# Optimization experiments

Hardware: AMD Instinct MI355X
Metric: run time of the kernel (lower is better)

Reference implementation:

```python
import jax
import jax.numpy as jnp
from jax import lax
import numpy as np

D_MODEL = 1024
BATCH = 4
SEQ = 8192
DEPTH = 4

HEAD_DIM = 64
N_HEADS = D_MODEL // HEAD_DIM
D_INNER = N_HEADS * HEAD_DIM
N_MIXERS = 4
ROPE_THETA = 500000.0
ROT_DIM = HEAD_DIM // 4
Q_BLOCK = 128
LN_EPS = 1e-5
DN_ALPHA = (2.0 * DEPTH) ** 0.25
DN_BETA = (8.0 * DEPTH) ** -0.25
MOBA_BLOCK = 256
MOBA_TOPK = 3
MOBA_Q_CHUNK = 16
SWA_WINDOW = 128
SWA_KV_HEADS = 4
DILATED_GROUPS = ((128, 1), (512, 4), (2048, 16))

SB_IN = 4 * D_INNER
MOBA_IN = 4 * D_INNER
SWA_IN = 2 * D_INNER + 2 * SWA_KV_HEADS * HEAD_DIM
DIL_IN = (3 * len(DILATED_GROUPS) + 1) * D_INNER


def layer_norm(x, g, b):
    xf = x.astype(jnp.float32)
    mu = jnp.mean(xf, axis=-1, keepdims=True)
    var = jnp.mean(jnp.square(xf - mu), axis=-1, keepdims=True)
    return ((xf - mu) * lax.rsqrt(var + LN_EPS) * g + b).astype(x.dtype)


def split_cols(p, sizes):
    idx = [int(c) for c in np.cumsum(sizes)[:-1]]
    return jnp.split(p, idx, axis=-1)


def rope_tables(seq_len):
    pos = jnp.arange(seq_len, dtype=jnp.float32)
    inv = ROPE_THETA ** (-jnp.arange(0, ROT_DIM, 2, dtype=jnp.float32) / ROT_DIM)
    ang = pos[:, None] * inv[None, :]
    return jnp.cos(ang)[:, None, :], jnp.sin(ang)[:, None, :]


def partial_rope(x, cos, sin):
    half = ROT_DIM // 2
    x1 = x[..., :half].astype(jnp.float32)
    x2 = x[..., half:ROT_DIM].astype(jnp.float32)
    r1 = (x1 * cos - x2 * sin).astype(x.dtype)
    r2 = (x2 * cos + x1 * sin).astype(x.dtype)
    return jnp.concatenate([r1, r2, x[..., ROT_DIM:]], axis=-1)


def stick_breaking_attn(q, k, v):
    B, S, H, Dh = q.shape
    nb = S // Q_BLOCK
    scale = Dh ** -0.5
    qb = q.reshape(B, nb, Q_BLOCK, H, Dh).transpose(1, 0, 3, 2, 4)
    kt = k.transpose(0, 2, 1, 3)
    vt = v.transpose(0, 2, 1, 3)
    kpos = jnp.arange(S)

    def one_block(args):
        qi, bi = args
        tpos = bi * Q_BLOCK + jnp.arange(Q_BLOCK)
        before = kpos[None, :] < tpos[:, None]
        z = jnp.einsum('bhqd,bhsd->bhqs', qi, kt).astype(jnp.float32) * scale
        log_1m = jnp.where(before, jax.nn.log_sigmoid(-z), 0.0)
        between = lax.cumsum(log_1m, axis=3, reverse=True) - log_1m
        log_a = jnp.where(before, jax.nn.log_sigmoid(z) + between, -jnp.inf)
        return jnp.einsum('bhqs,bhsd->bhqd', jnp.exp(log_a).astype(vt.dtype), vt)

    out = lax.map(one_block, (qb, jnp.arange(nb)))
    return out.transpose(1, 0, 3, 2, 4).reshape(B, S, H, Dh)


def moba_attn(q, k, v):
    B, S, H, Dh = q.shape
    scale = Dh ** -0.5
    nkb = -(-S // MOBA_BLOCK)
    pad = nkb * MOBA_BLOCK - S
    qt = q.transpose(0, 2, 1, 3)
    kp = jnp.pad(k.transpose(0, 2, 1, 3), ((0, 0), (0, 0), (0, pad), (0, 0)))
    vp = jnp.pad(v.transpose(0, 2, 1, 3), ((0, 0), (0, 0), (0, pad), (0, 0)))
    kblk = kp.reshape(B, H, nkb, MOBA_BLOCK, Dh)
    vblk = vp.reshape(B, H, nkb, MOBA_BLOCK, Dh)
    k_mean = jnp.mean(kblk.astype(jnp.float32), axis=3)
    gate = jnp.einsum('bhsd,bhnd->bhsn', qt.astype(jnp.float32), k_mean)
    q_blk = jnp.arange(S) // MOBA_BLOCK
    fully_past = jnp.arange(nkb)[None, :] < q_blk[:, None]
    gate = jnp.where(fully_past, gate, -jnp.inf)
    topk = min(MOBA_TOPK, nkb)
    _, sel = lax.top_k(gate, topk)
    sel_ok = sel < q_blk[:, None]

    C = MOBA_Q_CHUNK
    nc = S // C
    n_sel = topk * MOBA_BLOCK
    q_c = qt.reshape(B, H, nc, C, Dh).transpose(2, 0, 1, 3, 4)
    sel_c = sel.reshape(B, H, nc, C, topk).transpose(2, 0, 1, 3, 4)
    ok_c = sel_ok.reshape(B, H, nc, C, topk).transpose(2, 0, 1, 3, 4)
    b_idx = jnp.arange(B)[:, None, None, None]
    h_idx = jnp.arange(H)[None, :, None, None]

    def one_chunk(args):
        qc, selc, okc, ci = args
        t = ci * C + jnp.arange(C)
        k_sel = kblk[b_idx, h_idx, selc]
        v_sel = vblk[b_idx, h_idx, selc]
        own = (ci * C) // MOBA_BLOCK * MOBA_BLOCK
        k_own = lax.dynamic_slice_in_dim(kp, own, MOBA_BLOCK, axis=2)
        v_own = lax.dynamic_slice_in_dim(vp, own, MOBA_BLOCK, axis=2)
        s_sel = jnp.einsum('bhqd,bhqnkd->bhqnk', qc, k_sel).astype(jnp.float32) * scale
        s_sel = jnp.where(okc[..., None], s_sel, -jnp.inf).reshape(B, H, C, n_sel)
        s_own = jnp.einsum('bhqd,bhkd->bhqk', qc, k_own).astype(jnp.float32) * scale
        s_own = jnp.where((own + jnp.arange(MOBA_BLOCK))[None, :] <= t[:, None], s_own, -jnp.inf)
        p = jax.nn.softmax(jnp.concatenate([s_sel, s_own], axis=-1), axis=-1).astype(v.dtype)
        o = jnp.einsum('bhqnk,bhqnkd->bhqd', p[..., :n_sel].reshape(B, H, C, topk, MOBA_BLOCK), v_sel)
        return o + jnp.einsum('bhqk,bhkd->bhqd', p[..., n_sel:], v_own)

    out = lax.map(one_chunk, (q_c, sel_c, ok_c, jnp.arange(nc)))
    return out.transpose(1, 0, 3, 2, 4).reshape(B, S, H, Dh)


def banded_attn(q, k, v, max_back, sink_logits=None):
    N, L, H, Dh = q.shape
    G = k.shape[2]
    R = H // G
    scale = Dh ** -0.5
    nb = -(-L // Q_BLOCK)
    Lp = nb * Q_BLOCK
    n_prev = -(-max_back // Q_BLOCK)
    span = (n_prev + 1) * Q_BLOCK
    qb = jnp.pad(q, ((0, 0), (0, Lp - L), (0, 0), (0, 0))).reshape(N, nb, Q_BLOCK, G, R, Dh)
    kv_pad = ((0, 0), (n_prev * Q_BLOCK, Lp - L), (0, 0), (0, 0))
    kp = jnp.pad(k, kv_pad)
    vp = jnp.pad(v, kv_pad)

    def band(t):
        return jnp.concatenate(
            [t[:, j * Q_BLOCK:j * Q_BLOCK + Lp].reshape(N, nb, Q_BLOCK, G, Dh) for j in range(n_prev + 1)],
            axis=2)

    kb = band(kp)
    vb = band(vp)
    s = jnp.einsum('nbqgrd,nbkgd->nbgrqk', qb, kb).astype(jnp.float32) * scale
    rel = jnp.arange(span) - n_prev * Q_BLOCK
    dist = jnp.arange(Q_BLOCK)[:, None] - rel[None, :]
    key_pos = (jnp.arange(nb) * Q_BLOCK)[:, None] + rel[None, :]
    valid = ((dist >= 0) & (dist <= max_back))[None] & (key_pos >= 0)[:, None, :]
    s = jnp.where(valid[None, :, None, None], s, -jnp.inf)
    m = jnp.max(s, axis=-1, keepdims=True)
    if sink_logits is not None:
        sink = sink_logits.astype(jnp.float32).reshape(1, 1, G, R, 1, 1)
        m = jnp.maximum(m, sink)
    e = jnp.exp(s - m)
    den = jnp.sum(e, axis=-1, keepdims=True)
    if sink_logits is not None:
        den = den + jnp.exp(sink - m)
    o = jnp.einsum('nbgrqk,nbkgd->nbqgrd', (e / den).astype(v.dtype), vb)
    lse = (m + jnp.log(den))[..., 0]
    o = o.reshape(N, Lp, H, Dh)[:, :L]
    lse = lse.transpose(0, 1, 4, 2, 3).reshape(N, Lp, H)[:, :L]
    return o, lse


def dilated_attn(q, k, v, window, dilation):
    B, S, H, Dh = q.shape
    L = S // dilation

    def to_streams(t):
        return t.reshape(B, L, dilation, H, Dh).transpose(0, 2, 1, 3, 4).reshape(B * dilation, L, H, Dh)

    o, lse = banded_attn(to_streams(q), to_streams(k), to_streams(v), window // dilation)
    o = o.reshape(B, dilation, L, H, Dh).transpose(0, 2, 1, 3, 4).reshape(B, S, H, Dh)
    lse = lse.reshape(B, dilation, L, H).transpose(0, 2, 1, 3).reshape(B, S, H)
    return o, lse


def stick_breaking_branch(h, w_in):
    B, S, _ = h.shape
    q, k, v, z = split_cols(h @ w_in, (D_INNER, D_INNER, D_INNER, D_INNER))
    shp = (B, S, N_HEADS, HEAD_DIM)
    y = stick_breaking_attn(q.reshape(shp), k.reshape(shp), v.reshape(shp))
    return y.reshape(B, S, D_INNER), z


def moba_branch(h, w_in, cos, sin):
    B, S, _ = h.shape
    q, k, v, z = split_cols(h @ w_in, (D_INNER, D_INNER, D_INNER, D_INNER))
    shp = (B, S, N_HEADS, HEAD_DIM)
    q = partial_rope(q.reshape(shp), cos, sin)
    k = partial_rope(k.reshape(shp), cos, sin)
    y = moba_attn(q, k, v.reshape(shp))
    return y.reshape(B, S, D_INNER), z


def swa_branch(h, w_in, sinks, cos, sin):
    B, S, _ = h.shape
    kvw = SWA_KV_HEADS * HEAD_DIM
    q, k, v, z = split_cols(h @ w_in, (D_INNER, kvw, kvw, D_INNER))
    q = partial_rope(q.reshape(B, S, N_HEADS, HEAD_DIM), cos, sin)
    k = partial_rope(k.reshape(B, S, SWA_KV_HEADS, HEAD_DIM), cos, sin)
    v = v.reshape(B, S, SWA_KV_HEADS, HEAD_DIM)
    y, _ = banded_attn(q, k, v, SWA_WINDOW - 1, sinks)
    return y.reshape(B, S, D_INNER), z


def dilated_branch(h, w_in, cos, sin):
    B, S, _ = h.shape
    n_g = len(DILATED_GROUPS)
    parts = split_cols(h @ w_in, (D_INNER,) * (3 * n_g + 1))
    z = parts[-1]
    shp = (B, S, N_HEADS, HEAD_DIM)
    outs = []
    lses = []
    for g, (window, dil) in enumerate(DILATED_GROUPS):
        q = partial_rope(parts[3 * g].reshape(shp), cos, sin)
        k = partial_rope(parts[3 * g + 1].reshape(shp), cos, sin)
        v = parts[3 * g + 2].reshape(shp)
        o, lse = dilated_attn(q, k, v, window, dil)
        outs.append(o)
        lses.append(lse)
    wts = jax.nn.softmax(jnp.stack(lses), axis=0)
    o_all = jnp.stack(outs)
    y = jnp.einsum('gbsh,gbshd->bshd', wts.astype(o_all.dtype), o_all)
    return y.reshape(B, S, D_INNER), z


def setup_inputs(seed: int = 0) -> dict:
    key = jax.random.key(seed)
    ks = jax.random.split(key, 20)

    def w(k, fan_in, fan_out, scale=1.0):
        return jax.random.normal(k, (fan_in, fan_out), jnp.float32) * (scale * fan_in ** -0.5)

    def gain(k):
        return 1.0 + 0.02 * jax.random.normal(k, (D_MODEL,), jnp.float32)

    def bias(k):
        return 0.02 * jax.random.normal(k, (D_MODEL,), jnp.float32)

    return {
        'x': jax.random.normal(ks[0], (BATCH, SEQ, D_MODEL), jnp.float32),
        'sb_w_in': w(ks[1], D_MODEL, SB_IN),
        'sb_w_out': w(ks[2], D_INNER, D_MODEL, DN_BETA),
        'ln0_g': gain(ks[3]),
        'ln0_b': bias(ks[4]),
        'moba_w_in': w(ks[5], D_MODEL, MOBA_IN),
        'moba_w_out': w(ks[6], D_INNER, D_MODEL, DN_BETA),
        'ln1_g': gain(ks[7]),
        'ln1_b': bias(ks[8]),
        'swa_w_in': w(ks[9], D_MODEL, SWA_IN),
# ... rest of the reference not shown
```

## Files before the change

### kernel.hip

```cpp
#include <hip/hip_runtime.h>
#include <hip/hip_cooperative_groups.h>
#include <cstdio>
#include <cstdint>
#include <cmath>
namespace cg = cooperative_groups;
namespace pg8 {
#define PG8_LAS __attribute__((address_space(3)))
typedef unsigned short bf16_t;
typedef short bf16x8 __attribute__((ext_vector_type(8)));
typedef float f32x4 __attribute__((ext_vector_type(4)));
typedef unsigned u32x4 __attribute__((ext_vector_type(4)));
constexpr int BM = 256, BK = 64, HALF = 128, HTB = HALF * BK * 2  , STAGE_BYTES = 8 * HTB, NXCD = 8, WGM = 8;

__host__ __device__ __forceinline__ int lds_byte(int r, int c) { const int st = (r >> 4) * 2 + (c >> 5), rr = r & 15, cc = c & 31, ob = rr * 64 + cc * 2; return st * 1024 + (ob ^ (((ob >> 9) & 1) << 5)); }
__host__ __device__ __forceinline__ void stage_rc(int b, int& R, int& C) { const int st = b / 1024, sb = b % 1024, swz = sb ^ (((sb >> 9) & 1) << 5); R = (st >> 1) * 16 + swz / 64; C = (st & 1) * 32 + (swz % 64) / 2; }
__host__ __device__ __forceinline__ int perm32(int rho) { const int n = rho >> 4, i = rho & 15; return 8 * (i >> 2) + 4 * n + (i & 3); }

struct Unit { int pm, pn; };
struct Gemm { const bf16_t* A; const bf16_t* Bt; int M, N, K; };

struct StaticOrder {
    int nM, nN, nwg, G, c;
    __host__ __device__ void init(int M, int N, int G_, int c_) { nM = M / BM; nN = N / BM; nwg = nM * nN; G = G_; c = c_; }
    __host__ __device__ bool next(int i, Unit& u) const {
        const long L = (long)i * G + c; if (L >= nwg) return false;
        int wgid = (int)L; { const int q = nwg / NXCD, r = nwg % NXCD, xcd = wgid % NXCD, off = wgid / NXCD; wgid = (xcd < r ? xcd * (q + 1) : r * (q + 1) + (xcd - r) * q) + off; }
        const int nig = WGM * nN, gid = wgid / nig, fm = gid * WGM, gsz = (nM - fm) < WGM ? (nM - fm) : WGM;
        u.pm = fm + ((wgid % nig) % gsz); u.pn = (wgid % nig) / gsz; return true;
    }
    __device__ __forceinline__ void a_ready(const Unit&) const {}
    __device__ __forceinline__ void done(const Unit&) const {}
};

__device__ __forceinline__ unsigned cvt_pk_bf16(float lo, float hi) { unsigned r; asm volatile("v_cvt_pk_bf16_f32 %0, %1, %2" : "=v"(r) : "v"(lo), "v"(hi)); return r; }
struct EpiIn {
    static constexpr bool PERM = true, AFTER_DRAIN = false;
    bf16_t* O; int ldc; int layer; const float* rope;
    __device__ __forceinline__ void operator()(const f32x4 (&acc)[2][2][4][2], const Unit& u, int wr, int wc, int fr, int fq) const {
        const int colt = u.pn * BM;
        int kind;
        if (layer == 0) { const int part = colt >> 10; kind = part == 0 ? 3 : (part == 3 ? 4 : 0); }
        else if (layer == 1) { const int part = colt >> 10; kind = part == 0 ? 2 : (part == 1 ? 1 : (part == 3 ? 4 : 0)); }
        else if (layer == 2) { kind = colt < 1024 ? 2 : (colt == 1024 ? 1 : (colt == 1280 ? 0 : 4)); }
        else { const int part = colt >> 10; const int t3 = part % 3; kind = part == 9 ? 4 : (t3 == 0 ? 2 : (t3 == 1 ? 1 : 0)); }
        const bool rope_on = (kind == 1 || kind == 2) && ((wc & 1) == 0);
        const float sc = kind == 2 ? 0.125f * 1.4426950408889634f : (kind == 3 ? 0.125f : 1.0f);
        const int row0 = u.pm * BM + wr * 64 + fr, col0 = colt + wc * 32 + 8 * fq;
#pragma unroll
        for (int ai = 0; ai < 2; ++ai)
#pragma unroll
            for (int m = 0; m < 4; ++m) {
                const int row = row0 + ai * HALF + m * 16;
                f32x4 c0 = {1.f, 1.f, 1.f, 1.f}, c1 = c0, s0 = {0.f, 0.f, 0.f, 0.f}, s1 = s0;
                if (rope_on) { const float* rp = rope + (size_t)(row & 8191) * 16; c0 = *(const f32x4*)rp; c1 = *(const f32x4*)(rp + 4); s0 = *(const f32x4*)(rp + 8); s1 = *(const f32x4*)(rp + 12);
                    if (fq == 0) { s0 = -s0; s1 = -s1; } if (fq >= 2) { c0 = (f32x4){1.f, 1.f, 1.f, 1.f}; c1 = c0; s0 = (f32x4){0.f, 0.f, 0.f, 0.f}; s1 = s0; } }
                bf16_t* rowp = O + (size_t)row * ldc + col0;
#pragma unroll
                for (int bj = 0; bj < 2; ++bj) {
                    f32x4 v0 = acc[ai][bj][m][0], v1 = acc[ai][bj][m][1];
                    if (rope_on) {
                        f32x4 o0, o1;
#pragma unroll
                        for (int e = 0; e < 4; ++e) { o0[e] = __shfl_xor(v0[e], 16); o1[e] = __shfl_xor(v1[e], 16); }
                        v0 = v0 * c0 + o0 * s0; v1 = v1 * c1 + o1 * s1;
                    }
                    v0 = v0 * sc; v1 = v1 * sc;
                    if (kind == 4) {
#pragma unroll
                        for (int e = 0; e < 4; ++e) { v0[e] = v0[e] * __builtin_amdgcn_rcpf(1.f + __builtin_amdgcn_exp2f(-1.4426950408889634f * v0[e])); v1[e] = v1[e] * __builtin_amdgcn_rcpf(1.f + __builtin_amdgcn_exp2f(-1.4426950408889634f * v1[e])); }
                    }
                    u32x4 w; w.x = cvt_pk_bf16(v0[0], v0[1]); w.y = cvt_pk_bf16(v0[2], v0[3]); w.z = cvt_pk_bf16(v1[0], v1[1]); w.w = cvt_pk_bf16(v1[2], v1[3]);
                    *(u32x4*)(rowp + bj * HALF) = w;
                }
            }
    }
};
struct EpiOut {
    static constexpr bool PERM = false, AFTER_DRAIN = false;
    const float* X; float* T; float alpha;
    __device__ __forceinline__ void operator()(const f32x4 (&acc)[2][2][4][2], const Unit& u, int wr, int wc, int fr, int fq) const {
        const int row0 = u.pm * BM + wr * 64 + fr, col0 = u.pn * BM + wc * 32 + 4 * fq;
#pragma unroll
        for (int ai = 0; ai < 2; ++ai)
#pragma unroll
            for (int m = 0; m < 4; ++m) {
                const size_t ro = (size_t)(row0 + ai * HALF + m * 16) * 1024 + col0;
#pragma unroll
                for (int bj = 0; bj < 2; ++bj)
#pragma unroll
                    for (int n = 0; n < 2; ++n) { const size_t o = ro + bj * HALF + 16 * n; const f32x4 x = *(const f32x4*)(X + o); *(f32x4*)(T + o) = x * alpha + acc[ai][bj][m][n]; }
            }
    }
};
template <class Epi, class Sched, bool ALIGN_EPI = false, bool SP2 = false>
__device__ __forceinline__ void gemm_phase(PG8_LAS unsigned char* lds, const Gemm g, const Sched& S, const Epi& E) {
    int tid_ = threadIdx.x; asm volatile("" : "+v"(tid_));
    const int tid = tid_, wid = __builtin_amdgcn_readfirstlane(tid >> 6), lane = tid & 63, wr = wid >> 2, wc = wid & 3, fr = lane & 15, fq = lane >> 4;
    const int K = g.K, nt = K / BK;
    unsigned voffA[2], voffB[2];
#pragma unroll
    for (int i = 0; i < 2; ++i) { int R, C; stage_rc(tid * 16 + i * 8192, R, C); const int Rb = Epi::PERM ? ((R & ~31) + perm32(R & 31)) : R;
        voffA[i] = (unsigned)(R * K + C) * 2u; voffB[i] = (unsigned)(Rb * K + C) * 2u; }
    const size_t kstep = (size_t)(BK * 2);
    const size_t hstep = (size_t)HALF * K * 2;
    const size_t tstep = 2 * hstep;
// ... 198 lines not shown
    const bf16x8 pf = pack_p(p0, p1);
#pragma unroll
    for (int dt = 0; dt < 4; ++dt) { o[dt] = o[dt] * al; o[dt] = MFMA16(vf[dt], pf, o[dt]); }
}
__device__ __forceinline__ void store_gated(const f32x4 (&o)[4], float inv, const bf16_t* zrow, bf16_t* yrow, int g) {
#pragma unroll
    for (int dt = 0; dt < 4; ++dt) { const u32x2 zz = *(const u32x2*)(zrow + 16 * dt + 4 * g);
        u32x2 w; w.x = pk2(o[dt][0] * inv * bflo(zz.x), o[dt][1] * inv * bfhi(zz.x)); w.y = pk2(o[dt][2] * inv * bflo(zz.y), o[dt][3] * inv * bfhi(zz.y));
        *(u32x2*)(yrow + 16 * dt + 4 * g) = w; }
}

__device__ __forceinline__ void sb_unit(const bf16_t* QKV, bf16_t* YG, int b, int h, int t0, LAS char* vst, int lane) {
    constexpr int ld = 4096;
    const int g = lane >> 4, ql = lane & 15;
    const bf16_t* Qh = QKV + h * 64; const bf16_t* Kh = QKV + 1024 + h * 64; const bf16_t* Vh = QKV + 2048 + h * 64; const bf16_t* Zh = QKV + 3072 + h * 64;
    const int rb = b * SEQ;
    bf16x8 qf[NQ][2]; f32x4 o[NQ][4]; float carry[NQ];
#pragma unroll
    for (int nq = 0; nq < NQ; ++nq) { const bf16_t* qp = Qh + (size_t)(rb + t0 + 16 * nq + ql) * ld + 8 * g; qf[nq][0] = ldg8(qp); qf[nq][1] = ldg8(qp + 32); carry[nq] = 0.f;
#pragma unroll
        for (int dt = 0; dt < 4; ++dt) o[nq][dt] = (f32x4){0.f, 0.f, 0.f, 0.f}; }
    bf16x8 kfn[2][2]; u32x4 vrn[4];
    { const int kb = t0 + QW - 32; int vt[4];
#pragma unroll
      for (int i = 0; i < 4; ++i) vt[i] = rb + kb + (lane >> 3) + 8 * i;
      load_kfrag(kfn, Kh, ld, rb + kb + ql, rb + kb + 16 + ql, g); load_vraw(vrn, Vh, ld, vt, lane); }
    for (int kb = t0 + QW - 32; kb >= 0; kb -= 32) {
        bf16x8 kf[2][2]; bf16x8 vf[4];
#pragma unroll
        for (int a = 0; a < 2; ++a)
#pragma unroll
            for (int c = 0; c < 2; ++c) kf[a][c] = kfn[a][c];
        stage_v(vst, vrn, lane);
        if (kb >= 32) { const int kn = kb - 32; int vt[4];
#pragma unroll
            for (int i = 0; i < 4; ++i) vt[i] = rb + kn + (lane >> 3) + 8 * i;
            load_kfrag(kfn, Kh, ld, rb + kn + ql, rb + kn + 16 + ql, g); load_vraw(vrn, Vh, ld, vt, lane); }
        read_vfrag(vf, vst, lane);
        bool alldone = true;
#pragma unroll
        for (int nq = 0; nq < NQ; ++nq) {
            const int t = t0 + 16 * nq + ql;
            if (kb >= t0 + 16 * nq + 16) continue;
            f32x4 z[2]; qk_tiles(z[0], z[1], kf, qf[nq]);
            f32x4 L[2], lb[2]; bool valid[2][4];
#pragma unroll
            for (int T = 0; T < 2; ++T)
#pragma unroll
                for (int e = 0; e < 4; ++e) { const float zz = z[T][e]; const int key = kb + 16 * T + 4 * g + e; valid[T][e] = key < t;
                    const float sp = fmaxf(zz, 0.f) + LN2F * flog2(1.f + fexp2(-LOG2E * fabsf(zz)));
                    L[T][e] = valid[T][e] ? -sp : 0.f; lb[T][e] = zz - sp; }
            float ex[2][4], G[2], TT[2];
#pragma unroll
            for (int T = 0; T < 2; ++T) { ex[T][3] = 0.f; ex[T][2] = L[T][3]; ex[T][1] = L[T][3] + L[T][2]; ex[T][0] = ex[T][1] + L[T][1]; const float tot = ex[T][0] + L[T][0];
                const float a1 = __shfl_down(tot, 16), a2 = __shfl_down(tot, 32), a3 = __shfl_down(tot, 48);
                G[T] = (g < 3 ? a1 : 0.f) + (g < 2 ? a2 : 0.f) + (g < 1 ? a3 : 0.f);
                TT[T] = __shfl(G[T] + tot, ql); }
            f32x4 p[2];
#pragma unroll
            for (int e = 0; e < 4; ++e) { const float b1 = carry[nq] + G[1] + ex[1][e], b0 = carry[nq] + TT[1] + G[0] + ex[0][e];
                p[1][e] = valid[1][e] ? fexp2(LOG2E * (lb[1][e] + b1)) : 0.f; p[0][e] = valid[0][e] ? fexp2(LOG2E * (lb[0][e] + b0)) : 0.f; }
            carry[nq] += TT[1] + TT[0];
            const bf16x8 pf = pack_p(p[0], p[1]);
#pragma unroll
            for (int dt = 0; dt < 4; ++dt) o[nq][dt] = MFMA16(vf[dt], pf, o[nq][dt]);
        }
#pragma unroll
        for (int nq = 0; nq < NQ; ++nq) alldone = alldone && (carry[nq] < -110.f);
        if (__all(alldone)) break;
    }
#pragma unroll
    for (int nq = 0; nq < NQ; ++nq) { const size_t row = (size_t)(rb + t0 + 16 * nq + ql); store_gated(o[nq], 1.f, Zh + row * ld, YG + row * DM + h * 64, g); }
}

#define LDS_BARRIER() asm volatile("s_waitcnt lgkmcnt(0)\n\ts_barrier" ::: "memory")
constexpr int BL_KIMG = 0, BL_VIMG = 384 * VROW;
template <int MODE>
__device__ __forceinline__ void band_lds_phase(bf16_t* QKV, bf16_t* YG, float* LSE, const float* sinks, LAS unsigned char* lds, int G, int tid) {
    const int lane = tid & 63, wave = __builtin_amdgcn_readfirstlane(tid >> 6), g = lane >> 4, ql = lane & 15;
    LAS char* Kimg = (LAS char*)lds + BL_KIMG; LAS char* Vimg = (LAS char*)lds + BL_VIMG;
    constexpr int NUNITS = MODE == 0 ? NBATCH * 4 * (SEQ / 64) : 3 * 1024;
    constexpr int ld = MODE == 0 ? 2560 : 10240, QSPAN = MODE == 0 ? 64 : 256, max_back = MODE == 0 ? 127 : 128;
    u32x4 pre[12]; bf16x8 qn[2][2];
#define BL_DECODE(U_) \
    int d_dil, d_i0, d_rowbase, d_h0; const bf16_t* d_K; \
    if (MODE == 0) { const int chunk = (U_) & 127, bk = (U_) >> 7; d_dil = 1; d_i0 = chunk * 64; d_rowbase = (bk >> 2) * SEQ; d_h0 = (bk & 3) * 4; d_K = QKV + 1024 + (bk & 3) * 64; } \
    else { const int grp = (U_) >> 10, v = (U_) & 1023; d_dil = grp == 0 ? 1 : (grp == 1 ? 4 : 16); const int nch = (SEQ / 256) / d_dil; const int chunk = v % nch, rest = v / nch; d_h0 = rest & 15; const int s = rest >> 4; \
        d_rowbase = (s / d_dil) * SEQ + (s % d_dil); d_i0 = chunk * 256; d_K = QKV + (size_t)(3 * grp + 1) * 1024 + d_h0 * 64; } \
    const int d_kw0 = d_i0 >= 128 ? d_i0 - 128 : 0, d_nrows = d_i0 + QSPAN - d_kw0; const bf16_t* d_V = d_K + (MODE == 0 ? 256 : 1024);
#define BL_LOAD(U_) do { BL_DECODE(U_) \
        const unsigned voff = (unsigned)(((tid >> 3) * d_dil * ld + 8 * (tid & 7)) * 2); const size_t cstride = (size_t)64 * d_dil * ld * 2; \
        const char* kbp = (const char*)(d_K + (size_t)(d_rowbase + d_kw0 * d_dil) * ld); const char* vbp = (const char*)(d_V + (size_t)(d_rowbase + d_kw0 * d_dil) * ld); \
        _Pragma("unroll") for (int c = 0; c < 6; ++c) { if (64 * c < d_nrows) { pre[c] = *(const u32x4*)(kbp + c * cstride + voff); pre[6 + c] = *(const u32x4*)(vbp + c * cstride + voff); } } \
        { const int h_ = MODE == 0 ? d_h0 + (wave & 3) : d_h0, q0_ = MODE == 0 ? d_i0 + 32 * (wave >> 2) : d_i0 + 32 * wave; const bf16_t* Qh_ = MODE == 0 ? QKV + h_ * 64 : d_K - 1024; \
          _Pragma("unroll") for (int nq = 0; nq < 2; ++nq) { const bf16_t* qp = Qh_ + (size_t)(d_rowbase + (q0_ + 16 * nq + ql) * d_dil) * ld + 8 * g; qn[nq][0] = ldg8(qp); qn[nq][1] = ldg8(qp + 32); } } } while (0)
    int U = (int)blockIdx.x;
    if (U < NUNITS) BL_LOAD(U);
    for (; U < NUNITS; U += G) {
        BL_DECODE(U)
        LDS_BARRIER();
        { LAS char* kw = Kimg + (tid >> 3) * VROW + (tid & 7) * 16; LAS char* vw = Vimg + (tid >> 3) * VROW + (tid & 7) * 16;
#pragma unroll
          for (int c = 0; c < 6; ++c) { if (64 * c < d_nrows) { *(LAS u32x4*)(kw + c * 64 * VROW) = pre[c]; *(LAS u32x4*)(vw + c * 64 * VROW) = pre[6 + c]; } } }
        LDS_BARRIER();
        bf16x8 qf[2][2];
#pragma unroll
        for (int nq = 0; nq < 2; ++nq) { qf[nq][0] = qn[nq][0]; qf[nq][1] = qn[nq][1]; }
        if (U + G < NUNITS) BL_LOAD(U + G);
        const int h = MODE == 0 ? d_h0 + (wave & 3) : d_h0, q0 = MODE == 0 ? d_i0 + 32 * (wave >> 2) : d_i0 + 32 * wave;
        const bf16_t* Qh = MODE == 0 ? QKV + h * 64 : d_K - 1024;
        f32x4 o[2][4]; float m[2], l[2];
        const float sink2 = MODE == 0 ? sinks[h] * LOG2E : 0.f;
#pragma unroll
        for (int nq = 0; nq < 2; ++nq) {
            m[nq] = MODE == 0 ? sink2 : -1e30f; l[nq] = (MODE == 0 && g == 0) ? 1.f : 0.f;
#pragma unroll
            for (int dt = 0; dt < 4; ++dt) o[nq][dt] = (f32x4){0.f, 0.f, 0.f, 0.f}; }
        const int kstart = q0 >= 128 ? q0 - 128 : 0;
        const int i16q = ql >> 2, i16p = ql & 3;
        for (int kb = kstart; kb < q0 + 32; kb += 32) {
            const int kr = kb - d_kw0;
            bf16x8 kf[2][2], vf[4];
#pragma unroll
            for (int T = 0; T < 2; ++T) { const LAS char* kp = Kimg + (kr + 16 * T + ql) * VROW + 16 * g; kf[T][0] = *(const LAS bf16x8*)kp; kf[T][1] = *(const LAS bf16x8*)(kp + 64); }
            { const LAS char* vb = Vimg + (kr + 4 * g + i16q) * VROW + 8 * i16p;
#pragma unroll
              for (int dt = 0; dt < 4; ++dt) { const s16x4 lo = vtr(vb + 32 * dt), hi = vtr(vb + 16 * VROW + 32 * dt); vf[dt] = (bf16x8){lo[0], lo[1], lo[2], lo[3], hi[0], hi[1], hi[2], hi[3]}; } }
#pragma unroll
            for (int nq = 0; nq < 2; ++nq) {
                const int qlo = q0 + 16 * nq;
                if (kb > qlo + 15 || kb + 31 < qlo - max_back) continue;
                const int qi = qlo + ql;
                f32x4 s[2]; qk_tiles(s[0], s[1], kf, qf[nq]);
                if (!(kb + 31 <= qlo && qlo + 15 - kb <= max_back)) {
#pragma unroll
                    for (int T = 0; T < 2; ++T)
#pragma unroll
                        for (int e = 0; e < 4; ++e) { const int dist = qi - (kb + 16 * T + 4 * g + e); s[T][e] = (dist >= 0 && dist <= max_back) ? s[T][e] : -__builtin_inff(); }
                }
                softmax_pv(s[0], s[1], m[nq], l[nq], o[nq], vf);
            }
        }
#pragma unroll
        for (int nq = 0; nq < 2; ++nq) {
            float lt = l[nq]; lt += __shfl_xor(lt, 16); lt += __shfl_xor(lt, 32);
            const float inv = 1.f / lt; const int tok = d_rowbase + (q0 + 16 * nq + ql) * d_dil;
            if (MODE == 0) store_gated(o[nq], inv, QKV + (size_t)tok * ld + 1536 + h * 64, YG + (size_t)tok * DM + h * 64, g);
            else {
                bf16_t* op = (bf16_t*)Qh + (size_t)tok * ld;
#pragma unroll
                for (int dt = 0; dt < 4; ++dt) { u32x2 w; w.x = pk2(o[nq][dt][0] * inv, o[nq][dt][1] * inv); w.y = pk2(o[nq][dt][2] * inv, o[nq][dt][3] * inv); *(u32x2*)(op + 16 * dt + 4 * g) = w; }
                if (g == 0) LSE[(size_t)((U >> 10) * 16384 + tok) * 16 + h] = (m[nq] + flog2(lt)) * LN2F;
            }
        }
    }
    __syncthreads();
#undef BL_DECODE
#undef BL_LOAD
}

__device__ __forceinline__ void moba_own_unit(const bf16_t* QKV, const bf16_t* KMH, const bf16_t* KML, bf16_t* YG, float* LSE0, unsigned* SEL, int b, int h, int t0, LAS char* vst, int lane) {
    constexpr int ld = 4096;
    const int g = lane >> 4, ql = lane & 15;
    const bf16_t* Qh = QKV + h * 64; const bf16_t* Kh = QKV + 1024 + h * 64; const bf16_t* Vh = QKV + 2048 + h * 64;
    const int rb = b * SEQ, QB = t0 >> 8;
    bf16x8 qf[NQ][2]; f32x4 o[NQ][4]; float m[NQ], l[NQ];
#pragma unroll
    for (int nq = 0; nq < NQ; ++nq) { const bf16_t* qp = Qh + (size_t)(rb + t0 + 16 * nq + ql) * ld + 8 * g; qf[nq][0] = ldg8(qp); qf[nq][1] = ldg8(qp + 32); m[nq] = -1e30f; l[nq] = 0.f;
#pragma unroll
        for (int dt = 0; dt < 4; ++dt) o[nq][dt] = (f32x4){0.f, 0.f, 0.f, 0.f}; }
    {
        const bf16_t* kmh = KMH + (size_t)((b * 16 + h) * 32) * 64; const bf16_t* kml = KML + (size_t)((b * 16 + h) * 32) * 64;
        bf16x8 ah[2][2], al[2][2];
#pragma unroll
        for (int T = 0; T < 2; ++T)
#pragma unroll
            for (int ks = 0; ks < 2; ++ks) { ah[T][ks] = ldg8(kmh + (16 * T + ql) * 64 + 32 * ks + 8 * g); al[T][ks] = ldg8(kml + (16 * T + ql) * 64 + 32 * ks + 8 * g); }
#pragma unroll
        for (int nq = 0; nq < NQ; ++nq) {
            f32x4 gt[2];
#pragma unroll
            for (int T = 0; T < 2; ++T) { f32x4 a = {0.f, 0.f, 0.f, 0.f}; a = MFMA16(al[T][0], qf[nq][0], a); a = MFMA16(al[T][1], qf[nq][1], a); a = MFMA16(ah[T][0], qf[nq][0], a); a = MFMA16(ah[T][1], qf[nq][1], a); gt[T] = a; }
            float gv[8];
#pragma unroll
            for (int T = 0; T < 2; ++T)
#pragma unroll
                for (int e = 0; e < 4; ++e) gv[4 * T + e] = (16 * T + 4 * g + e) < QB ? gt[T][e] : -__builtin_inff();
            unsigned s = 0u;
#pragma unroll
            for (int r = 0; r < 3; ++r) {
                float bv = -__builtin_inff(); int bi = 64;
#pragma unroll
                for (int c = 0; c < 8; ++c) { const int idx = 16 * (c >> 2) + 4 * g + (c & 3); if (gv[c] > bv) { bv = gv[c]; bi = idx; } }
#pragma unroll
                for (int off = 16; off < 64; off <<= 1) { const float ov = __shfl_xor(bv, off); const int oi = __shfl_xor(bi, off); if (ov > bv || (ov == bv && oi < bi)) { bv = ov; bi = oi; } }
                if (bi < 32) { s |= 1u << bi;
#pragma unroll
                    for (int c = 0; c < 8; ++c) { const int idx = 16 * (c >> 2) + 4 * g + (c & 3); if (idx == bi) gv[c] = -__builtin_inff(); } }
            }
            if (g == 0) SEL[(size_t)(b * 16 + h) * SEQ + t0 + 16 * nq + ql] = s;
        }
    }
    const int kend = t0 + QW;
    bf16x8 kfn[2][2]; u32x4 vrn[4];
#define MOBA_PREFETCH(kb_) do { const int kb__ = rb + (kb_); int vt[4]; \
        _Pragma("unroll") for (int i = 0; i < 4; ++i) vt[i] = kb__ + (lane >> 3) + 8 * i; \
        load_kfrag(kfn, Kh, ld, kb__ + ql, kb__ + 16 + ql, g); load_vraw(vrn, Vh, ld, vt, lane); } while (0)
    MOBA_PREFETCH(QB * 256);
    for (int kb = QB * 256; kb < kend; kb += 32) {
        bf16x8 kf[2][2]; bf16x8 vf[4];
#pragma unroll
        for (int a = 0; a < 2; ++a)
#pragma unroll
            for (int c = 0; c < 2; ++c) kf[a][c] = kfn[a][c];
        stage_v(vst, vrn, lane);
        if (kb + 32 < kend) MOBA_PREFETCH(kb + 32);
        read_vfrag(vf, vst, lane);
#pragma unroll
        for (int nq = 0; nq < NQ; ++nq) {
            if (kb > t0 + 16 * nq + 15) continue;
            const int t = t0 + 16 * nq + ql;
            f32x4 s[2]; qk_tiles(s[0], s[1], kf, qf[nq]);
            if (kb + 31 > t0 + 16 * nq) {
#pragma unroll
                for (int T = 0; T < 2; ++T)
#pragma unroll
                    for (int e = 0; e < 4; ++e) { const int key = kb + 16 * T + 4 * g + e; s[T][e] = (key <= t) ? s[T][e] : -__builtin_inff(); }
            }
            softmax_pv(s[0], s[1], m[nq], l[nq], o[nq], vf);
        }
    }
#undef MOBA_PREFETCH
#pragma unroll
    for (int nq = 0; nq < NQ; ++nq) { float lt = l[nq]; lt += __shfl_xor(lt, 16); lt += __shfl_xor(lt, 32);
        const float inv = 1.f / lt; const size_t row = (size_t)(rb + t0 + 16 * nq + ql); bf16_t* op = YG + row * DM + h * 64;
#pragma unroll
        for (int dt = 0; dt < 4; ++dt) { u32x2 w; w.x = pk2(o[nq][dt][0] * inv, o[nq][dt][1] * inv); w.y = pk2(o[nq][dt][2] * inv, o[nq][dt][3] * inv); *(u32x2*)(op + 16 * dt + 4 * g) = w; }
        if (g == 0) LSE0[row * 16 + h] = (m[nq] + flog2(lt)) * LN2F; }
}

constexpr int MR_KIMG = 0, MR_VIMG = 36864, MR_LIST = 73728, MR_CNT = 73728 + 32768;
__device__ __forceinline__ void moba_routed_unit(const bf16_t* QKV, const unsigned* SEL, bf16_t* YG, float* LSE0, bf16_t* PA, float* LSEA, bf16_t* PB, float* LSEB,
                                                 int b, int h, int j, LAS unsigned char* lds, int tid) {
    constexpr int ld = 4096;
    const int lane = tid & 63, wave = __builtin_amdgcn_readfirstlane(tid >> 6), g = lane >> 4, ql = lane & 15;
    LAS char* Kimg = (LAS char*)lds + MR_KIMG; LAS char* Vimg = (LAS char*)lds + MR_VIMG; LAS unsigned* list = (LAS unsigned*)(lds + MR_LIST); LAS unsigned* cnt = (LAS unsigned*)(lds + MR_CNT);
    LDS_BARRIER();
    if (tid == 0) *cnt = 0u;
    const int rb = b * SEQ + j * 256;
#pragma unroll
    for (int i = 0; i < 4; ++i) { const int chunk = tid + 512 * i, row = chunk >> 3, c = chunk & 7; const bf16_t* src = QKV + (size_t)(rb + row) * ld + h * 64 + 8 * c;
        *(LAS u32x4*)(Kimg + row * VROW + c * 16) = *(const u32x4*)(src + 1024); *(LAS u32x4*)(Vimg + row * VROW + c * 16) = *(const u32x4*)(src + 2048); }
    LDS_BARRIER();
    const unsigned* selp = SEL + (size_t)(b * 16 + h) * SEQ;
    {
        unsigned mks[16];
#pragma unroll
        for (int i = 0; i < 16; ++i) { const int tb = (j + 1) * 256 + wave * 64 + 512 * i; mks[i] = tb < SEQ ? selp[tb + lane] : 0u; }
#pragma unroll
        for (int i = 0; i < 16; ++i) { const int tb = (j + 1) * 256 + wave * 64 + 512 * i; if (tb >= SEQ) break;
            const unsigned mk = mks[i]; const bool hit = (mk >> j) & 1u;
            const unsigned long long bal = __ballot(hit); const unsigned nh = (unsigned)__popcll(bal);
            unsigned base = 0u; if (lane == 0 && nh) base = __hip_atomic_fetch_add(cnt, nh, __ATOMIC_RELAXED, __HIP_MEMORY_SCOPE_WORKGROUP);
            base = (unsigned)__builtin_amdgcn_readfirstlane((int)base);
            if (hit) { const unsigned rank = __builtin_popcount(mk & ((1u << j) - 1u)); const unsigned pos = base + (unsigned)__popcll(bal & ((1ull << lane) - 1ull)); list[pos] = (unsigned)(tb + lane) | (rank << 16); } }
    }
    LDS_BARRIER();
    const int n = (int)*cnt, ntiles = (n + 15) >> 4;
    unsigned e_n = 0u; bool valid_n = false; bf16x8 q0n = {0, 0, 0, 0, 0, 0, 0, 0}, q1n = q0n; u32x2 ovn[4]; float oldn = 0.f;
#pragma unroll
    for (int dt = 0; dt < 4; ++dt) ovn[dt] = (u32x2){0u, 0u};
#define MR_FETCH(tile_) do { const int idx_ = 16 * (tile_) + ql; valid_n = idx_ < n; e_n = list[valid_n ? idx_ : n - 1]; const size_t row_ = (size_t)(b * SEQ + (int)(e_n & 0xffffu)); \
        const bf16_t* qp_ = QKV + row_ * ld + h * 64 + 8 * g; q0n = ldg8(qp_); q1n = ldg8(qp_ + 32); \
        if (valid_n && (e_n >> 16) == 0u) { oldn = LSE0[row_ * 16 + h]; const bf16_t* op_ = YG + row_ * DM + h * 64 + 4 * g; \
            _Pragma("unroll") for (int dt = 0; dt < 4; ++dt) ovn[dt] = *(const u32x2*)(op_ + 16 * dt); } } while (0)
    if (wave < ntiles) MR_FETCH(wave);
    for (int tile = wave; tile < ntiles; tile += NWAVES) {
        const bool valid = valid_n; const unsigned e = e_n; const int t = (int)(e & 0xffffu), rank = (int)(e >> 16);
        const size_t row = (size_t)(b * SEQ + t);
        const bf16x8 q0 = q0n, q1 = q1n; const float old = oldn; u32x2 ov[4];
#pragma unroll
        for (int dt = 0; dt < 4; ++dt) ov[dt] = ovn[dt];
        if (tile + NWAVES < ntiles) MR_FETCH(tile + NWAVES);
        f32x4 s[16]; float mx = -1e30f;
#pragma unroll
        for (int T = 0; T < 16; ++T) { const LAS char* kp = Kimg + (16 * T + ql) * VROW + 16 * g; const bf16x8 a0 = *(const LAS bf16x8*)kp, a1 = *(const LAS bf16x8*)(kp + 64);
            f32x4 a = {0.f, 0.f, 0.f, 0.f}; a = MFMA16(a0, q0, a); a = MFMA16(a1, q1, a); s[T] = a; mx = fmaxf(mx, fmaxf(fmaxf(s[T][0], s[T][1]), fmaxf(s[T][2], s[T][3]))); }
        mx = fmaxf(mx, __shfl_xor(mx, 16)); mx = fmaxf(mx, __shfl_xor(mx, 32));
        float l = 0.f; f32x4 o[4];
#pragma unroll
        for (int dt = 0; dt < 4; ++dt) o[dt] = (f32x4){0.f, 0.f, 0.f, 0.f};
        const int i16q = ql >> 2, i16p = ql & 3;
#pragma unroll
        for (int k8 = 0; k8 < 8; ++k8) { f32x4 p0, p1;
#pragma unroll
            for (int c = 0; c < 4; ++c) { p0[c] = fexp2(s[2 * k8][c] - mx); p1[c] = fexp2(s[2 * k8 + 1][c] - mx); }
            l += ((p0[0] + p0[1]) + (p0[2] + p0[3])) + ((p1[0] + p1[1]) + (p1[2] + p1[3]));
            const bf16x8 pf = pack_p(p0, p1);
            const LAS char* vb = Vimg + (32 * k8 + 4 * g + i16q) * VROW + 8 * i16p;
#pragma unroll
            for (int dt = 0; dt < 4; ++dt) { const s16x4 lo = vtr(vb + 32 * dt), hi = vtr(vb + 16 * VROW + 32 * dt);
                const bf16x8 vf = (bf16x8){lo[0], lo[1], lo[2], lo[3], hi[0], hi[1], hi[2], hi[3]}; o[dt] = MFMA16(vf, pf, o[dt]); } }
        l += __shfl_xor(l, 16); l += __shfl_xor(l, 32);
        const float inv = 1.f / l, lse = (mx + flog2(l)) * LN2F;
        if (valid) {
            if (rank == 0) {
                const float mm = fmaxf(old, lse); const float wo = fexp2((old - mm) * LOG2E), wn = fexp2((lse - mm) * LOG2E); const float i2 = 1.f / (wo + wn);
                const float co = wo * i2, cn = wn * i2 * inv; bf16_t* op = YG + row * DM + h * 64;
#pragma unroll
                for (int dt = 0; dt < 4; ++dt) {
                    u32x2 w; w.x = pk2(co * bflo(ov[dt].x) + cn * o[dt][0], co * bfhi(ov[dt].x) + cn * o[dt][1]); w.y = pk2(co * bflo(ov[dt].y) + cn * o[dt][2], co * bfhi(ov[dt].y) + cn * o[dt][3]); *(u32x2*)(op + 16 * dt + 4 * g) = w; }
                if (g == 0) LSE0[row * 16 + h] = mm + flog2(wo + wn) * LN2F;
            } else {
                bf16_t* op = (rank == 1 ? PA : PB) + row * DM + h * 64; float* lp = (rank == 1 ? LSEA : LSEB);
#pragma unroll
                for (int dt = 0; dt < 4; ++dt) { u32x2 w; w.x = pk2(o[dt][0] * inv, o[dt][1] * inv); w.y = pk2(o[dt][2] * inv, o[dt][3] * inv); *(u32x2*)(op + 16 * dt + 4 * g) = w; }
// ... 192 lines not shown
            w.z = pk2((w0 * bflo(a.z) + w1 * bflo(bq.z) + w2 * bflo(cq.z)) * bflo(z.z), (w0 * bfhi(a.z) + w1 * bfhi(bq.z) + w2 * bfhi(cq.z)) * bfhi(z.z));
            w.w = pk2((w0 * bflo(a.w) + w1 * bflo(bq.w) + w2 * bflo(cq.w)) * bflo(z.w), (w0 * bfhi(a.w) + w1 * bfhi(bq.w) + w2 * bfhi(cq.w)) * bfhi(z.w));
            *(u32x4*)(YG + off) = w; }
    }
    PH_END;
    PH_IF GEMM_OUT(1, X);
    PH_END;
    PH_IF LN_PHASE(7, 8, true);
    PH_END;
    PH_IF GEMM_IN(2, XN, MTOK, 2560);
    PH_END;
    PH_IF {
        band_lds_phase<0>(QKV, YG, nullptr, args.in[10], ldsl, G, tid);
    }
    PH_END;
    PH_IF GEMM_OUT(2, X);
    PH_END;
    PH_IF LN_PHASE(12, 13, true);
    PH_END;
#pragma unroll 1
    for (int half = 0; half < 2; ++half) {
        PH_IF GEMM_IN(3, XN + (size_t)half * 16384 * DM, 16384, 10240);
        PH_END;
        PH_IF {
            band_lds_phase<1>(QKV, YG, LSE0, nullptr, ldsl, G, tid);
        }
        PH_END;
        PH_IF {
            const int gt = blockIdx.x * (NWAVES * 64) + tid, NGT = G * NWAVES * 64;
            for (int idx = gt; idx < 16384 * 128; idx += NGT) { const int row = idx >> 7, c8 = (idx & 127) * 8, h = c8 >> 6;
                const float l0 = LSE0[(size_t)row * 16 + h], l1 = LSE0[(size_t)(16384 + row) * 16 + h], l2 = LSE0[(size_t)(32768 + row) * 16 + h];
                const float mx = fmaxf(l0, fmaxf(l1, l2)); float w0 = fexp2((l0 - mx) * LOG2E), w1 = fexp2((l1 - mx) * LOG2E), w2 = fexp2((l2 - mx) * LOG2E);
                const float inv = 1.f / (w0 + w1 + w2); w0 *= inv; w1 *= inv; w2 *= inv;
                const bf16_t* rp = QKV + (size_t)row * 10240 + c8;
                const u32x4 a = *(const u32x4*)rp, bq = *(const u32x4*)(rp + 3072), cq = *(const u32x4*)(rp + 6144), z = *(const u32x4*)(rp + 9216);
                u32x4 w;
                w.x = pk2((w0 * bflo(a.x) + w1 * bflo(bq.x) + w2 * bflo(cq.x)) * bflo(z.x), (w0 * bfhi(a.x) + w1 * bfhi(bq.x) + w2 * bfhi(cq.x)) * bfhi(z.x));
                w.y = pk2((w0 * bflo(a.y) + w1 * bflo(bq.y) + w2 * bflo(cq.y)) * bflo(z.y), (w0 * bfhi(a.y) + w1 * bfhi(bq.y) + w2 * bfhi(cq.y)) * bfhi(z.y));
                w.z = pk2((w0 * bflo(a.z) + w1 * bflo(bq.z) + w2 * bflo(cq.z)) * bflo(z.z), (w0 * bfhi(a.z) + w1 * bfhi(bq.z) + w2 * bfhi(cq.z)) * bfhi(z.z));
                w.w = pk2((w0 * bflo(a.w) + w1 * bflo(bq.w) + w2 * bflo(cq.w)) * bflo(z.w), (w0 * bfhi(a.w) + w1 * bfhi(bq.w) + w2 * bfhi(cq.w)) * bfhi(z.w));
                *(u32x4*)(YG + ((size_t)half * 16384 + row) * DM + c8) = w; }
        }
        PH_END;
    }
    PH_IF GEMM_OUT(3, X);
    PH_END;
    PH_IF LN_PHASE(16, 17, false);
#undef IN
#undef PH_IF
#undef PH_END
}

#ifndef N_LAUNCH_MODE
#define N_LAUNCH_MODE 1
#endif
extern "C" void kernel_launch(void* const* d_in, const int* in_sizes, int n_in, void* d_out, int out_size, void* d_ws, size_t ws_size, hipStream_t stream) {
    static int grid = 0;
    if (grid == 0) {
        if (n_in != 18 || in_sizes[0] != MTOK * DM || out_size != MTOK * DM || ws_size < WS_END) { fprintf(stderr, "kernel_launch: unexpected shapes / workspace (n_in %d, ws %zu)\n", n_in, ws_size); grid = -1; return; }
        int dev = 0, cus = 0, per_cu = 0;
        hipGetDevice(&dev); hipDeviceGetAttribute(&cus, hipDeviceAttributeMultiprocessorCount, dev);
        hipFuncSetAttribute((const void*)hybrid_fwd, hipFuncAttributeMaxDynamicSharedMemorySize, LDS_BYTES);
        hipOccupancyMaxActiveBlocksPerMultiprocessor(&per_cu, (const void*)hybrid_fwd, NWAVES * 64, LDS_BYTES);
        (void)hipGetLastError();
        if (per_cu < 1) per_cu = 1;
        grid = cus;
    }
    if (grid < 0) return;
// ... 14 lines not shown
```

Before: 3.263 ms.

## Store dilated-layer QKV head-major and make prefetch loads unconditional

The layer-3 input GEMM epilogue now writes Q/K/V/Z in a head-major layout (part, batch-half, head, seq, 64), so the dilated band attention reads contiguous 128-byte rows instead of strided 10240-wide rows. The band, combine and LSE indexing are updated to match, and the band unit decode is reordered so heads vary fastest. Prefetches in the band, MoBA and merge kernels become unconditional with clamped indices and scalarised addresses, which removes divergent branches at the cost of some redundant loads. The stick-breaking loop also skips query tiles whose carry is already below -110, treating the remaining contributions as negligible, which slightly changes the numerics.

```diff
diff --git a/kernel.hip b/kernel.hip
--- a/kernel.hip
+++ b/kernel.hip
@@ -46,6 +46,8 @@
         const bool rope_on = (kind == 1 || kind == 2) && ((wc & 1) == 0);
         const float sc = kind == 2 ? 0.125f * 1.4426950408889634f : (kind == 3 ? 0.125f : 1.0f);
         const int row0 = u.pm * BM + wr * 64 + fr, col0 = colt + wc * 32 + 8 * fq;
+        const bool hm = layer == 3; const size_t rstride = hm ? 64 : (size_t)ldc; const size_t bjoff = hm ? (size_t)2 * 8192 * 64 : (size_t)HALF;
+        bf16_t* lanebase = hm ? O + ((size_t)((((colt >> 10) * 2 + (row0 >> 13)) * 16 + ((colt & 1023) >> 6) + (wc >> 1)) * 8192) + (row0 & 8191)) * 64 + 32 * (wc & 1) + 8 * fq : O + (size_t)row0 * ldc + col0;
 #pragma unroll
         for (int ai = 0; ai < 2; ++ai)
 #pragma unroll
@@ -54,7 +56,7 @@
                 f32x4 c0 = {1.f, 1.f, 1.f, 1.f}, c1 = c0, s0 = {0.f, 0.f, 0.f, 0.f}, s1 = s0;
                 if (rope_on) { const float* rp = rope + (size_t)(row & 8191) * 16; c0 = *(const f32x4*)rp; c1 = *(const f32x4*)(rp + 4); s0 = *(const f32x4*)(rp + 8); s1 = *(const f32x4*)(rp + 12);
                     if (fq == 0) { s0 = -s0; s1 = -s1; } if (fq >= 2) { c0 = (f32x4){1.f, 1.f, 1.f, 1.f}; c1 = c0; s0 = (f32x4){0.f, 0.f, 0.f, 0.f}; s1 = s0; } }
-                bf16_t* rowp = O + (size_t)row * ldc + col0;
+                bf16_t* rowp = lanebase + (size_t)(ai * HALF + m * 16) * rstride;
 #pragma unroll
                 for (int bj = 0; bj < 2; ++bj) {
                     f32x4 v0 = acc[ai][bj][m][0], v1 = acc[ai][bj][m][1];
@@ -70,7 +72,7 @@
                         for (int e = 0; e < 4; ++e) { v0[e] = v0[e] * __builtin_amdgcn_rcpf(1.f + __builtin_amdgcn_exp2f(-1.4426950408889634f * v0[e])); v1[e] = v1[e] * __builtin_amdgcn_rcpf(1.f + __builtin_amdgcn_exp2f(-1.4426950408889634f * v1[e])); }
                     }
                     u32x4 w; w.x = cvt_pk_bf16(v0[0], v0[1]); w.y = cvt_pk_bf16(v0[2], v0[3]); w.z = cvt_pk_bf16(v1[0], v1[1]); w.w = cvt_pk_bf16(v1[2], v1[3]);
-                    *(u32x4*)(rowp + bj * HALF) = w;
+                    *(u32x4*)(rowp + bj * bjoff) = w;
                 }
             }
     }
@@ -335,7 +337,7 @@
 #pragma unroll
             for (int c = 0; c < 2; ++c) kf[a][c] = kfn[a][c];
         stage_v(vst, vrn, lane);
-        if (kb >= 32) { const int kn = kb - 32; int vt[4];
+        { const int kn = kb >= 32 ? kb - 32 : 0; int vt[4];
 #pragma unroll
             for (int i = 0; i < 4; ++i) vt[i] = rb + kn + (lane >> 3) + 8 * i;
             load_kfrag(kfn, Kh, ld, rb + kn + ql, rb + kn + 16 + ql, g); load_vraw(vrn, Vh, ld, vt, lane); }
@@ -345,6 +347,7 @@
         for (int nq = 0; nq < NQ; ++nq) {
             const int t = t0 + 16 * nq + ql;
             if (kb >= t0 + 16 * nq + 16) continue;
+            if (__all(carry[nq] < -110.f)) continue;
             f32x4 z[2]; qk_tiles(z[0], z[1], kf, qf[nq]);
             f32x4 L[2], lb[2]; bool valid[2][4];
 #pragma unroll
@@ -383,19 +386,21 @@
     const int lane = tid & 63, wave = __builtin_amdgcn_readfirstlane(tid >> 6), g = lane >> 4, ql = lane & 15;
     LAS char* Kimg = (LAS char*)lds + BL_KIMG; LAS char* Vimg = (LAS char*)lds + BL_VIMG;
     constexpr int NUNITS = MODE == 0 ? NBATCH * 4 * (SEQ / 64) : 3 * 1024;
-    constexpr int ld = MODE == 0 ? 2560 : 10240, QSPAN = MODE == 0 ? 64 : 256, max_back = MODE == 0 ? 127 : 128;
+    constexpr int ld = MODE == 0 ? 2560 : 64, QSPAN = MODE == 0 ? 64 : 256, max_back = MODE == 0 ? 127 : 128;
     u32x4 pre[12]; bf16x8 qn[2][2];
 #define BL_DECODE(U_) \
-    int d_dil, d_i0, d_rowbase, d_h0; const bf16_t* d_K; \
-    if (MODE == 0) { const int chunk = (U_) & 127, bk = (U_) >> 7; d_dil = 1; d_i0 = chunk * 64; d_rowbase = (bk >> 2) * SEQ; d_h0 = (bk & 3) * 4; d_K = QKV + 1024 + (bk & 3) * 64; } \
-    else { const int grp = (U_) >> 10, v = (U_) & 1023; d_dil = grp == 0 ? 1 : (grp == 1 ? 4 : 16); const int nch = (SEQ / 256) / d_dil; const int chunk = v % nch, rest = v / nch; d_h0 = rest & 15; const int s = rest >> 4; \
-        d_rowbase = (s / d_dil) * SEQ + (s % d_dil); d_i0 = chunk * 256; d_K = QKV + (size_t)(3 * grp + 1) * 1024 + d_h0 * 64; } \
-    const int d_kw0 = d_i0 >= 128 ? d_i0 - 128 : 0, d_nrows = d_i0 + QSPAN - d_kw0; const bf16_t* d_V = d_K + (MODE == 0 ? 256 : 1024);
+    int d_dil, d_i0, d_rowbase, d_h0, d_bl = 0; const bf16_t* d_K; \
+    if (MODE == 0) { const int kvh_ = (U_) & 3, chunk = ((U_) >> 2) & 127, b_ = (U_) >> 9; d_dil = 1; d_i0 = chunk * 64; d_rowbase = b_ * SEQ; d_h0 = kvh_ * 4; d_K = QKV + 1024 + kvh_ * 64; }     \
+    else { const int grp = (U_) >> 10, v = (U_) & 1023; d_dil = grp == 0 ? 1 : (grp == 1 ? 4 : 16); const int nch = (SEQ / 256) / d_dil; d_h0 = v & 15; const int rest = v >> 4; const int chunk = rest % nch, s = rest / nch; \
+        d_bl = s / d_dil; d_rowbase = s % d_dil; d_i0 = chunk * 256; d_K = QKV + (size_t)((((3 * grp + 1) * 2 + d_bl) * 16 + d_h0) * SEQ) * 64; } \
+    const int d_kw0 = d_i0 >= 128 ? d_i0 - 128 : 0, d_nrows = d_i0 + QSPAN - d_kw0; const bf16_t* d_V = d_K + (MODE == 0 ? 256 : 2 * 16 * SEQ * 64);
 #define BL_LOAD(U_) do { BL_DECODE(U_) \
         const unsigned voff = (unsigned)(((tid >> 3) * d_dil * ld + 8 * (tid & 7)) * 2); const size_t cstride = (size_t)64 * d_dil * ld * 2; \
         const char* kbp = (const char*)(d_K + (size_t)(d_rowbase + d_kw0 * d_dil) * ld); const char* vbp = (const char*)(d_V + (size_t)(d_rowbase + d_kw0 * d_dil) * ld); \
-        _Pragma("unroll") for (int c = 0; c < 6; ++c) { if (64 * c < d_nrows) { pre[c] = *(const u32x4*)(kbp + c * cstride + voff); pre[6 + c] = *(const u32x4*)(vbp + c * cstride + voff); } } \
-        { const int h_ = MODE == 0 ? d_h0 + (wave & 3) : d_h0, q0_ = MODE == 0 ? d_i0 + 32 * (wave >> 2) : d_i0 + 32 * wave; const bf16_t* Qh_ = MODE == 0 ? QKV + h_ * 64 : d_K - 1024; \
+        _Pragma("unroll") for (int c = 0; c < 6; ++c) { { const int cc_ = __builtin_amdgcn_readfirstlane(64 * c < d_nrows ? c : 0);     \
+            const char* kc_ = kbp + cc_ * cstride; const char* vc_ = vbp + cc_ * cstride; asm volatile("" : "+s"(kc_), "+s"(vc_));     \
+            pre[c] = *(const u32x4*)(kc_ + voff); pre[6 + c] = *(const u32x4*)(vc_ + voff); } } \
+        { const int h_ = MODE == 0 ? d_h0 + (wave & 3) : d_h0, q0_ = MODE == 0 ? d_i0 + 32 * (wave >> 2) : d_i0 + 32 * wave; const bf16_t* Qh_ = MODE == 0 ? QKV + h_ * 64 : d_K - 2 * 16 * SEQ * 64; \
           _Pragma("unroll") for (int nq = 0; nq < 2; ++nq) { const bf16_t* qp = Qh_ + (size_t)(d_rowbase + (q0_ + 16 * nq + ql) * d_dil) * ld + 8 * g; qn[nq][0] = ldg8(qp); qn[nq][1] = ldg8(qp + 32); } } } while (0)
     int U = (int)blockIdx.x;
     if (U < NUNITS) BL_LOAD(U);
@@ -404,14 +409,14 @@
         LDS_BARRIER();
         { LAS char* kw = Kimg + (tid >> 3) * VROW + (tid & 7) * 16; LAS char* vw = Vimg + (tid >> 3) * VROW + (tid & 7) * 16;
 #pragma unroll
-          for (int c = 0; c < 6; ++c) { if (64 * c < d_nrows) { *(LAS u32x4*)(kw + c * 64 * VROW) = pre[c]; *(LAS u32x4*)(vw + c * 64 * VROW) = pre[6 + c]; } } }
+          for (int c = 0; c < 6; ++c) { *(LAS u32x4*)(kw + c * 64 * VROW) = pre[c]; *(LAS u32x4*)(vw + c * 64 * VROW) = pre[6 + c]; } }
         LDS_BARRIER();
         bf16x8 qf[2][2];
 #pragma unroll
         for (int nq = 0; nq < 2; ++nq) { qf[nq][0] = qn[nq][0]; qf[nq][1] = qn[nq][1]; }
-        if (U + G < NUNITS) BL_LOAD(U + G);
+        { const int Un = __builtin_amdgcn_readfirstlane(U + G < NUNITS ? U + G : U); BL_LOAD(Un); }
         const int h = MODE == 0 ? d_h0 + (wave & 3) : d_h0, q0 = MODE == 0 ? d_i0 + 32 * (wave >> 2) : d_i0 + 32 * wave;
-        const bf16_t* Qh = MODE == 0 ? QKV + h * 64 : d_K - 1024;
+        const bf16_t* Qh = MODE == 0 ? QKV + h * 64 : d_K - 2 * 16 * SEQ * 64;
         f32x4 o[2][4]; float m[2], l[2];
         const float sink2 = MODE == 0 ? sinks[h] * LOG2E : 0.f;
 #pragma unroll
@@ -453,7 +458,7 @@
                 bf16_t* op = (bf16_t*)Qh + (size_t)tok * ld;
 #pragma unroll
                 for (int dt = 0; dt < 4; ++dt) { u32x2 w; w.x = pk2(o[nq][dt][0] * inv, o[nq][dt][1] * inv); w.y = pk2(o[nq][dt][2] * inv, o[nq][dt][3] * inv); *(u32x2*)(op + 16 * dt + 4 * g) = w; }
-                if (g == 0) LSE[(size_t)((U >> 10) * 16384 + tok) * 16 + h] = (m[nq] + flog2(lt)) * LN2F;
+                if (g == 0) LSE[(size_t)((U >> 10) * 16384 + d_bl * SEQ + tok) * 16 + h] = (m[nq] + flog2(lt)) * LN2F;
             }
         }
     }
@@ -517,7 +522,7 @@
 #pragma unroll
             for (int c = 0; c < 2; ++c) kf[a][c] = kfn[a][c];
         stage_v(vst, vrn, lane);
-        if (kb + 32 < kend) MOBA_PREFETCH(kb + 32);
+        MOBA_PREFETCH(kb + 32 < kend ? kb + 32 : kb);
         read_vfrag(vf, vst, lane);
 #pragma unroll
         for (int nq = 0; nq < NQ; ++nq) {
@@ -575,7 +580,7 @@
     for (int dt = 0; dt < 4; ++dt) ovn[dt] = (u32x2){0u, 0u};
 #define MR_FETCH(tile_) do { const int idx_ = 16 * (tile_) + ql; valid_n = idx_ < n; e_n = list[valid_n ? idx_ : n - 1]; const size_t row_ = (size_t)(b * SEQ + (int)(e_n & 0xffffu)); \
         const bf16_t* qp_ = QKV + row_ * ld + h * 64 + 8 * g; q0n = ldg8(qp_); q1n = ldg8(qp_ + 32); \
-        if (valid_n && (e_n >> 16) == 0u) { oldn = LSE0[row_ * 16 + h]; const bf16_t* op_ = YG + row_ * DM + h * 64 + 4 * g; \
+        { oldn = LSE0[row_ * 16 + h]; const bf16_t* op_ = YG + row_ * DM + h * 64 + 4 * g;     \
             _Pragma("unroll") for (int dt = 0; dt < 4; ++dt) ovn[dt] = *(const u32x2*)(op_ + 16 * dt); } } while (0)
     if (wave < ntiles) MR_FETCH(wave);
     for (int tile = wave; tile < ntiles; tile += NWAVES) {
@@ -584,7 +589,7 @@
         const bf16x8 q0 = q0n, q1 = q1n; const float old = oldn; u32x2 ov[4];
 #pragma unroll
         for (int dt = 0; dt < 4; ++dt) ov[dt] = ovn[dt];
-        if (tile + NWAVES < ntiles) MR_FETCH(tile + NWAVES);
+        { const int tn = tile + NWAVES < ntiles ? tile + NWAVES : tile; MR_FETCH(tn); }
         f32x4 s[16]; float mx = -1e30f;
 #pragma unroll
         for (int T = 0; T < 16; ++T) { const LAS char* kp = Kimg + (16 * T + ql) * VROW + 16 * g; const bf16x8 a0 = *(const LAS bf16x8*)kp, a1 = *(const LAS bf16x8*)(kp + 64);
@@ -843,8 +848,8 @@
                 const float l0 = LSE0[(size_t)row * 16 + h], l1 = LSE0[(size_t)(16384 + row) * 16 + h], l2 = LSE0[(size_t)(32768 + row) * 16 + h];
                 const float mx = fmaxf(l0, fmaxf(l1, l2)); float w0 = fexp2((l0 - mx) * LOG2E), w1 = fexp2((l1 - mx) * LOG2E), w2 = fexp2((l2 - mx) * LOG2E);
                 const float inv = 1.f / (w0 + w1 + w2); w0 *= inv; w1 *= inv; w2 *= inv;
-                const bf16_t* rp = QKV + (size_t)row * 10240 + c8;
-                const u32x4 a = *(const u32x4*)rp, bq = *(const u32x4*)(rp + 3072), cq = *(const u32x4*)(rp + 6144), z = *(const u32x4*)(rp + 9216);
+                const bf16_t* rp = QKV + ((size_t)(((row >> 13) * 16 + h) * SEQ) + (row & (SEQ - 1))) * 64 + (c8 & 63); constexpr size_t PST = (size_t)2 * 16 * SEQ * 64;
+                const u32x4 a = *(const u32x4*)rp, bq = *(const u32x4*)(rp + 3 * PST), cq = *(const u32x4*)(rp + 6 * PST), z = *(const u32x4*)(rp + 9 * PST);
                 u32x4 w;
                 w.x = pk2((w0 * bflo(a.x) + w1 * bflo(bq.x) + w2 * bflo(cq.x)) * bflo(z.x), (w0 * bfhi(a.x) + w1 * bfhi(bq.x) + w2 * bfhi(cq.x)) * bfhi(z.x));
                 w.y = pk2((w0 * bflo(a.y) + w1 * bflo(bq.y) + w2 * bflo(cq.y)) * bflo(z.y), (w0 * bfhi(a.y) + w1 * bfhi(bq.y) + w2 * bfhi(cq.y)) * bfhi(z.y));
```

After: 3.179 ms. 2.6% less time.
